# Optimization experiments

Measured on AMD Instinct MI355X. Metric: run time of the kernel, lower is better.

Reference implementation:

```python
"""One inference step of a hybrid diffusion / flow-matching backbone (context-as-prefix, adaLN).

Each of the DEPTH layers runs three token mixers in parallel on the same RMS-normalised,
adaLN-modulated input, all fed by ONE combined input projection:
  A) 2-D neighbourhood attention over the latent grid (8 heads x 64) with a learned per-head
     relative-position bias; latent queries additionally attend to ALL context keys in the same softmax.
  B) multi-scale pooling mixer (4 channel groups, centred mean windows 2/4/8/16, minus token).
  C) Conformer convolution module (GLU -> depthwise conv width 31 -> LayerNorm -> swish).
Each branch is projected to D_MODEL, merged with per-channel sigmoid gates (from the input), then one
output projection; gated residual; then a SwiGLU FFN sub-layer; one final RMSNorm.
Context tokens use c_ctx for modulation and only see context tokens; latent tokens use c.

Inputs:
  x_prompt (BATCH, SEQ, D_MODEL)        context tokens of new requests (group i)
  x_sample (DEC_BATCH, DEC_SEQ, D_MODEL) noisy latent tokens (group ii), grid width GRID_W
  cache_k, cache_v (DEC_BATCH, DEPTH, PAST_LEN, NA_HEADS, NA_HEAD_DIM) cached context keys / values
  c (DEC_BATCH, D_MODEL) conditioning vectors; c_ctx (D_MODEL,) learned context conditioning
  followed by the per-layer weights (stacked over DEPTH) and final_g.
Output tuple:
  (y_prompt (BATCH, SEQ, D_MODEL),
   y_sample (DEC_BATCH, DEC_SEQ, D_MODEL),
   new_k (BATCH, DEPTH, SEQ, NA_HEADS, NA_HEAD_DIM),
   new_v (BATCH, DEPTH, SEQ, NA_HEADS, NA_HEAD_DIM))
"""
import jax, jax.numpy as jnp
from jax import lax
import numpy as np

D_MODEL = 1024
BATCH = 16
SEQ = 256
DEPTH = 4
DEC_BATCH = 2
DEC_SEQ = 1024
PAST_LEN = 256

GRID_W = 64
NA_HEADS = 8
NA_HEAD_DIM = D_MODEL // 16
NA_WIDTH = NA_HEADS * NA_HEAD_DIM
NA_KH = 8
NA_KW = 16
POOL_WINDOWS = (2, 4, 8, 16)
POOL_GROUPS = 4
POOL_WIDTH = D_MODEL // 4
POOL_GROUP_DIM = POOL_WIDTH // POOL_GROUPS
CONV_WIDTH = D_MODEL // 4
CONV_K = 31
N_BRANCH = 3
N_IN = 3 * NA_WIDTH + POOL_WIDTH + 2 * CONV_WIDTH + N_BRANCH * D_MODEL
FFN_HIDDEN = ((8 * D_MODEL + 3 * 256 - 1) // (3 * 256)) * 256
N_MOD = 6
EPS = 1e-6
NEG_INF = -1e30


def _rmsnorm(x, g):
    xf = x.astype(jnp.float32)
    y = xf * lax.rsqrt(jnp.mean(xf * xf, axis=-1, keepdims=True) + EPS)
    return (y * g.astype(jnp.float32)).astype(x.dtype)


def _layernorm(x, g, b):
    xf = x.astype(jnp.float32)
    mu = jnp.mean(xf, axis=-1, keepdims=True)
    xc = xf - mu
    y = xc * lax.rsqrt(jnp.mean(xc * xc, axis=-1, keepdims=True) + EPS)
    return (y * g.astype(jnp.float32) + b.astype(jnp.float32)).astype(x.dtype)


def _modulation(cond, w_mod, b_mod):
    m = jax.nn.silu(cond) @ w_mod + b_mod
    return jnp.split(m[:, None, :], N_MOD, axis=-1)


def _split_in(u):
    B, L, _ = u.shape
    bounds = np.cumsum([NA_WIDTH, NA_WIDTH, NA_WIDTH, POOL_WIDTH, 2 * CONV_WIDTH]).tolist()
    q, k, v, p_in, c_in, g_in = jnp.split(u, bounds, axis=-1)
    shp = (B, L, NA_HEADS, NA_HEAD_DIM)
    return q.reshape(shp), k.reshape(shp), v.reshape(shp), p_in, c_in, g_in


def _context_attention(q, k, v):
    B, L, H, dh = q.shape
    s = jnp.einsum('bqhd,bkhd->bhqk', q, k).astype(jnp.float32) * (dh ** -0.5)
    p = jax.nn.softmax(s, axis=-1).astype(v.dtype)
    return jnp.einsum('bhqk,bkhd->bqhd', p, v).reshape(B, L, H * dh)


def _neighbourhood_attention(q, k, v, k_ctx, v_ctx, rpb):
    B, L, H, dh = q.shape
    rows = L // GRID_W
    kh = min(NA_KH, rows)
    r = jnp.arange(rows)
    row_start = jnp.clip(r - kh // 2, 0, rows - kh)
    row_idx = row_start[:, None] + jnp.arange(kh)[None, :]
    c = jnp.arange(GRID_W)
    col_start = jnp.clip(c - NA_KW // 2, 0, GRID_W - NA_KW)
    col_in = (c[None, :] >= col_start[:, None]) & (c[None, :] < col_start[:, None] + NA_KW)
    qg = q.reshape(B, rows, GRID_W, H, dh)
    kg = k.reshape(B, rows, GRID_W, H, dh)[:, row_idx]
    vg = v.reshape(B, rows, GRID_W, H, dh)[:, row_idx]
    scale = dh ** -0.5
    s_loc = jnp.einsum('brqhd,brjkhd->bhrqjk', qg, kg).astype(jnp.float32) * scale
    ri = (row_idx - r[:, None]) + NA_KH - 1
    ci = jnp.clip(c[None, :] - c[:, None], -(NA_KW - 1), NA_KW - 1) + NA_KW - 1
    bias = rpb[:, ri[:, None, :, None], ci[None, :, None, :]]
    s_loc = jnp.where(col_in[None, None, None, :, None, :],
                      s_loc + bias[None].astype(jnp.float32), NEG_INF)
    s_ctx = jnp.einsum('brqhd,bchd->bhrqc', qg, k_ctx).astype(jnp.float32) * scale
    n_loc = kh * GRID_W
    s = jnp.concatenate([s_loc.reshape(B, H, rows, GRID_W, n_loc), s_ctx], axis=-1)
    p = jax.nn.softmax(s, axis=-1)
    p_loc = p[..., :n_loc].reshape(B, H, rows, GRID_W, kh, GRID_W).astype(v.dtype)
    p_ctx = p[..., n_loc:].astype(v.dtype)
    o = (jnp.einsum('bhrqjk,brjkhd->brqhd', p_loc, vg)
         + jnp.einsum('bhrqc,bchd->brqhd', p_ctx, v_ctx))
    return o.reshape(B, L, H * dh)


def _pool_mixer(p_in, w_pool, pool_scale):
    B, L, C = p_in.shape
    pf = p_in.astype(jnp.float32)
    cs = jnp.concatenate([jnp.zeros((B, 1, C), jnp.float32), lax.cumsum(pf, axis=1)], axis=1)
    t = jnp.arange(L)
    outs = []
    for g, w in enumerate(POOL_WINDOWS):
        lo = jnp.clip(t - w // 2, 0, L)
        hi = jnp.clip(t - w // 2 + w, 0, L)
        seg = cs[:, :, g * POOL_GROUP_DIM:(g + 1) * POOL_GROUP_DIM]
        cnt = (hi - lo).astype(jnp.float32)[None, :, None]
        outs.append((seg[:, hi] - seg[:, lo]) / cnt)
    pooled = (jnp.concatenate(outs, axis=-1) - pf).astype(p_in.dtype)
    y = jnp.einsum('blgc,gcd->blgd', pooled.reshape(B, L, POOL_GROUPS, POOL_GROUP_DIM), w_pool)
    return y.reshape(B, L, POOL_WIDTH) * pool_scale


def _conv_mixer(c_in, w_dw, b_dw, conv_norm_g, conv_norm_b):
    a, g = jnp.split(c_in, 2, axis=-1)
    h = a * jax.nn.sigmoid(g)
    h = lax.conv_general_dilated(h, w_dw[:, None, :], window_strides=(1,),
                                 padding=[(CONV_K // 2, CONV_K // 2)],
                                 dimension_numbers=('NWC', 'WIO', 'NWC'),
                                 feature_group_count=CONV_WIDTH) + b_dw
    h = _layernorm(h, conv_norm_g, conv_norm_b)
    return jax.nn.silu(h)


def _layer(x, mod, k_ctx, v_ctx, norm1_g, norm2_g, w_in, b_gate, rpb, w_oa, w_pool, pool_scale,
           w_ob, w_dw, b_dw, conv_norm_g, conv_norm_b, w_oc, w_out, w_gu, w_down):
    shift1, scale1, gate1, shift2, scale2, gate2 = mod
    B, L, D = x.shape
    h = _rmsnorm(x, norm1_g) * (1 + scale1) + shift1
    u = h @ w_in
    q, k, v, p_in, c_in, g_in = _split_in(u)
    if k_ctx is None:
        y_a = _context_attention(q, k, v)
        kv_out = (k, v)
    else:
        y_a = _neighbourhood_attention(q, k, v, k_ctx, v_ctx, rpb)
        kv_out = None
    y_a = y_a @ w_oa
    y_b = _pool_mixer(p_in, w_pool, pool_scale) @ w_ob
    y_c = _conv_mixer(c_in, w_dw, b_dw, conv_norm_g, conv_norm_b) @ w_oc
    gates = jax.nn.sigmoid(g_in + b_gate).reshape(B, L, N_BRANCH, D)
    merged = gates[:, :, 0] * y_a + gates[:, :, 1] * y_b + gates[:, :, 2] * y_c
    x = x + gate1 * (merged @ w_out)
    h2 = _rmsnorm(x, norm2_g) * (1 + scale2) + shift2
    a, b = jnp.split(h2 @ w_gu, 2, axis=-1)
    x = x + gate2 * ((jax.nn.silu(a) * b) @ w_down)
    return x, kv_out


def setup_inputs(seed: int = 0) -> dict:
    key = jax.random.key(seed)
    ks = jax.random.split(key, 32)

    def nrm(k, shape, scale):
        return scale * jax.random.normal(k, shape, jnp.float32)

    D = D_MODEL
    kv_shape = (DEC_BATCH, DEPTH, PAST_LEN, NA_HEADS, NA_HEAD_DIM)
    return {
        "x_prompt": nrm(ks[0], (BATCH, SEQ, D), 1.0),
        "x_sample": nrm(ks[1], (DEC_BATCH, DEC_SEQ, D), 1.0),
        "cache_k": nrm(ks[2], kv_shape, 1.0),
        "cache_v": nrm(ks[3], kv_shape, 1.0),
        "c": nrm(ks[4], (DEC_BATCH, D), 1.0),
        "c_ctx": nrm(ks[5], (D,), 1.0),
        "w_mod": nrm(ks[6], (DEPTH, D, N_MOD * D), 0.5 * D ** -0.5),
        "b_mod": nrm(ks[7], (DEPTH, N_MOD * D), 0.02),
        "norm1_g": 1.0 + nrm(ks[8], (DEPTH, D), 0.05),
        "norm2_g": 1.0 + nrm(ks[9], (DEPTH, D), 0.05),
        "w_in": nrm(ks[10], (DEPTH, D, N_IN), D ** -0.5),
        "b_gate": nrm(ks[11], (DEPTH, N_BRANCH * D), 0.02),
        "rpb": nrm(ks[12], (DEPTH, NA_HEADS, 2 * NA_KH - 1, 2 * NA_KW - 1), 0.1),
        "w_oa": nrm(ks[13], (DEPTH, NA_WIDTH, D), NA_WIDTH ** -0.5),
        "w_pool": nrm(ks[14], (DEPTH, POOL_GROUPS, POOL_GROUP_DIM, POOL_GROUP_DIM), POOL_GROUP_DIM ** -0.5),
        "pool_scale": 1.0 + nrm(ks[15], (DEPTH, POOL_WIDTH), 0.05),
        "w_ob": nrm(ks[16], (DEPTH, POOL_WIDTH, D), POOL_WIDTH ** -0.5),
        "w_dw": nrm(ks[17], (DEPTH, CONV_K, CONV_WIDTH), CONV_K ** -0.5),
        "b_dw": nrm(ks[18], (DEPTH, CONV_WIDTH), 0.02),
        "conv_norm_g": 1.0 + nrm(ks[19], (DEPTH, CONV_WIDTH), 0.05),
        "conv_norm_b": nrm(ks[20], (DEPTH, CONV_WIDTH), 0.02),
        "w_oc": nrm(ks[21], (DEPTH, CONV_WIDTH, D), CONV_WIDTH ** -0.5),
        "w_out": nrm(ks[22], (DEPTH, D, D), D ** -0.5),
        "w_gu": nrm(ks[23], (DEPTH, D, 2 * FFN_HIDDEN), D ** -0.5),
        "w_down": nrm(ks[24], (DEPTH, FFN_HIDDEN, D), FFN_HIDDEN ** -0.5),
        "final_g": 1.0 + nrm(ks[25], (D,), 0.05),
    }


def reference(x_prompt, x_sample, cache_k, cache_v, c, c_ctx, w_mod, b_mod, norm1_g, norm2_g,
              w_in, b_gate, rpb, w_oa, w_pool, pool_scale, w_ob, w_dw, b_dw, conv_norm_g,
              conv_norm_b, w_oc, w_out, w_gu, w_down, final_g):
    xp = x_prompt
    xs = x_sample
    ks_out, vs_out = [], []
    for l in range(DEPTH):
        prm = dict(norm1_g=norm1_g[l], norm2_g=norm2_g[l], w_in=w_in[l], b_gate=b_gate[l],
                   rpb=rpb[l], w_oa=w_oa[l], w_pool=w_pool[l], pool_scale=pool_scale[l],
                   w_ob=w_ob[l], w_dw=w_dw[l], b_dw=b_dw[l], conv_norm_g=conv_norm_g[l],
                   conv_norm_b=conv_norm_b[l], w_oc=w_oc[l], w_out=w_out[l], w_gu=w_gu[l],
                   w_down=w_down[l])
        mod_ctx = _modulation(c_ctx[None, :], w_mod[l], b_mod[l])
        mod_lat = _modulation(c, w_mod[l], b_mod[l])
        xp, kv = _layer(xp, mod_ctx, None, None, **prm)
        xs, _ = _layer(xs, mod_lat, cache_k[:, l], cache_v[:, l], **prm)
        ks_out.append(kv[0])
        vs_out.append(kv[1])
    y_prompt = _rmsnorm(xp, final_g)
    y_sample = _rmsnorm(xs, final_g)
    new_k = jnp.stack(ks_out, axis=1)
    new_v = jnp.stack(vs_out, axis=1)
    return (y_prompt, y_sample, new_k, new_v)
```

## Files before the change

kernel.hip:

```cpp
#include <hip/hip_runtime.h>
#include <cstdio>
#include <cstdint>

#ifndef MK_PER_PHASE
#define MK_PER_PHASE 0
#endif

#ifndef MK_REPEAT
#define MK_REPEAT 0
#endif
#define MK_REPS(bit) ((MK_REPEAT >> (bit)) & 1 ? 2 : 1)
#ifndef MK_VAR
#define MK_VAR 0
#endif

constexpr int D = 1024, MP = 4096, MS = 2048, M = MP + MS, DEPTH = 4;
constexpr int NIN = 5376, FFN = 2816, NGU = 2 * FFN, NMOD = 6 * D;
constexpr int NAW = 512, PW = 256, CW = 256, CONVK = 31;
constexpr float EPS = 1e-6f;
constexpr float LOG2E = 1.4426950408889634f;
constexpr float QSCALE = 0.125f * LOG2E;

constexpr size_t MiB = 1u << 20;
constexpr size_t WS_CTL = 0, CTL_ZERO_BYTES = 5 * MiB / 4;
// ... 146 lines not shown
            const char* a1 = cA + (size_t)(t + 1) * kstep;
            const char* a2 = last ? nA : cA + (size_t)(t + 2) * kstep; const char* b2 = last ? nB : cB + (size_t)(t + 2) * kstep;
            const char* a3 = a2 + kstep; const char* b3 = b2 + kstep;
            PG8_LDB(B0, 0, 0); PG8_LDB(B1, 0, 1); PG8_SCHED; PG8_LDA(At, 0, 0); PG8_STAGE(PG8_SA(1, 1), a1 + hstepA, voffA);
            PG8_WAIT_V(8); PG8_WAIT_L(0); PG8_BAR; if (do0) { PG8_MMA(0, 0, At, B0); PG8_MMA(0, 1, At, B1); } PG8_BAR; PG8_SCHED;
            PG8_LDA(At, 0, 1); PG8_STAGE(PG8_SB(0, 0), b2, voffB); PG8_STAGE(PG8_SB(0, 1), b2 + hstepB, voffB); PG8_STAGE(PG8_SA(0, 0), a2, voffA);
            PG8_WAIT_V(8); PG8_WAIT_L(0); PG8_BAR; if (do1) { PG8_MMA(1, 0, At, B0); PG8_MMA(1, 1, At, B1); } PG8_BAR; PG8_SCHED;
            PG8_LDB(B0, 1, 0); PG8_LDB(B1, 1, 1); PG8_SCHED; PG8_LDA(At, 1, 0); PG8_STAGE(PG8_SA(0, 1), a2 + hstepA, voffA);
            PG8_WAIT_V(8); PG8_WAIT_L(0); PG8_BAR; if (do0) { PG8_MMA(0, 0, At, B0); PG8_MMA(0, 1, At, B1); } PG8_BAR; PG8_SCHED;
            PG8_LDA(At, 1, 1); PG8_STAGE(PG8_SB(1, 0), b3, voffB); PG8_STAGE(PG8_SB(1, 1), b3 + hstepB, voffB); PG8_STAGE(PG8_SA(1, 0), a3, voffA);
            PG8_WAIT_V(8); PG8_WAIT_L(0); PG8_BAR; if (do1) { PG8_MMA(1, 0, At, B0); PG8_MMA(1, 1, At, B1); } PG8_BAR; PG8_SCHED;
        }
        if (wr == 0) PG8_BAR;
        E(acc, cur, wr, wc, fr, fq);
        if (!has_next) break;
#pragma unroll
        for (int a = 0; a < 2; ++a)
#pragma unroll
            for (int b = 0; b < 2; ++b)
#pragma unroll
                for (int m = 0; m < 4; ++m)
#pragma unroll
                    for (int n = 0; n < 2; ++n) acc[a][b][m][n] = (f32x4){0.f, 0.f, 0.f, 0.f};
        cur = nxt; cA = nA; cB = nB; ++ui;
        if (wr == 1) PG8_BAR;
    }
    PG8_WAIT_V(0);
    PG8_BAR;
#undef PG8_SA
#undef PG8_SB
#undef PG8_STAGE
#undef PG8_LDA
#undef PG8_LDB
#undef PG8_MMA
#undef PG8_WAIT_V
#undef PG8_WAIT_L
#undef PG8_BAR
#undef PG8_SCHED
}
}

typedef f32x4 Acc[2][2][4][2];

struct EpiIn {
    const float* rss; const float* c1; const float* bgate;
    bf16_t *Q, *K, *Vt, *Pin, *Cin, *G; float *outk, *outv;
    __device__ __forceinline__ void operator()(const Acc& acc, const pg8::Unit& u, int wr, int wc, int fr, int fq) const {
        const int pn = u.pn, pm = u.pm, mr = mod_row_of_pm(pm);
        const int cb = pn * 256 + wc * 32 + 8 * fq;
        f32x4 cv[2][2];
#pragma unroll
        for (int bj = 0; bj < 2; ++bj)
#pragma unroll
            for (int n = 0; n < 2; ++n) cv[bj][n] = *(const f32x4*)(c1 + (size_t)mr * NIN + cb + bj * 128 + 4 * n);
        float rinvs[2][4];
#pragma unroll
        for (int ai = 0; ai < 2; ++ai)
#pragma unroll
            for (int m = 0; m < 4; ++m) rinvs[ai][m] = rss[pm * 256 + ai * 128 + wr * 64 + m * 16 + fr];
#pragma unroll
        for (int ai = 0; ai < 2; ++ai)
#pragma unroll
            for (int m = 0; m < 4; ++m) {
                const int row = pm * 256 + ai * 128 + wr * 64 + m * 16 + fr;
                const float rinv = 1.0f / sqrtf(rinvs[ai][m] * (1.0f / D) + EPS);
#pragma unroll
                for (int bj = 0; bj < 2; ++bj) {
                    const int col = cb + bj * 128;
                    f32x4 v0 = acc[ai][bj][m][0] * rinv + cv[bj][0], v1 = acc[ai][bj][m][1] * rinv + cv[bj][1];
                    if (pn < 2) {
                        *(u32x4*)(Q + (size_t)row * NAW + col) = pk8(v0 * QSCALE, v1 * QSCALE);
                    } else if (pn < 4) {
                        const int c = col - 512;
                        *(u32x4*)(K + (size_t)row * NAW + c) = pk8(v0, v1);
                        if (pm < 16) { float* o = outk + ((size_t)(pm * DEPTH * 256 + (row & 255))) * 512 + c; __builtin_nontemporal_store(v0, (f32x4*)o); __builtin_nontemporal_store(v1, (f32x4*)(o + 4)); }
                    } else if (pn < 6) {
                        const int c = col - 1024, h = c >> 6, d = c & 63;
                        if (pm < 16) { float* o = outv + ((size_t)(pm * DEPTH * 256 + (row & 255))) * 512 + c; __builtin_nontemporal_store(v0, (f32x4*)o); __builtin_nontemporal_store(v1, (f32x4*)(o + 4)); }
                        bf16_t* vb; int L;
                        if (pm < 16) { L = 256; vb = Vt + ((size_t)((pm * 8 + h) * 64 + d)) * 256 + pos_of_key(row & 255); }
                        else { const int rs = row - MP, bs = rs >> 10; L = 1024; vb = Vt + VT_SAMPLE_OFF + ((size_t)((bs * 8 + h) * 64 + d)) * 1024 + pos_of_key(rs & 1023); }
                        const u32x4 w = pk8(v0, v1);
                        vb[0] = (bf16_t)(w.x & 0xffff); vb[(size_t)L] = (bf16_t)(w.x >> 16); vb[(size_t)2 * L] = (bf16_t)(w.y & 0xffff); vb[(size_t)3 * L] = (bf16_t)(w.y >> 16);
                        vb[(size_t)4 * L] = (bf16_t)(w.z & 0xffff); vb[(size_t)5 * L] = (bf16_t)(w.z >> 16); vb[(size_t)6 * L] = (bf16_t)(w.w & 0xffff); vb[(size_t)7 * L] = (bf16_t)(w.w >> 16);
                    } else if (pn == 6) {
                        *(u32x4*)(Pin + (size_t)row * PW + (col - 1536)) = pk8(v0, v1);
                    } else if (pn < 9) {
                        *(u32x4*)(Cin + (size_t)row * 512 + (col - 1792)) = pk8(v0, v1);
                    } else {
                        v0 += *(const f32x4*)(bgate + (col - 2304)); v1 += *(const f32x4*)(bgate + (col - 2304) + 4);
#pragma unroll
                        for (int e = 0; e < 4; ++e) { v0[e] = sigmoidf_(v0[e]); v1[e] = sigmoidf_(v1[e]); }
                        *(u32x4*)(G + (size_t)row * 3072 + (col - 2304)) = pk8(v0, v1);
                    }
                }
                asm volatile("" ::: "memory");
            }
    }
};

struct EpiBranch {
    const bf16_t* G; float* mf; bf16_t* mb;
    __device__ __forceinline__ void operator()(const Acc& acc, const pg8::Unit& u, int wr, int wc, int fr, int fq) const {
        const int cb = u.pn * 256 + wc * 32 + 8 * fq, kind = u.kind;
#pragma unroll
        for (int ai = 0; ai < 2; ++ai)
#pragma unroll
            for (int m = 0; m < 4; ++m) {
                const int row = u.pm * 256 + ai * 128 + wr * 64 + m * 16 + fr;
#pragma unroll
                for (int bj = 0; bj < 2; ++bj) {
                    const int col = cb + bj * 128;
                    const u32x4 gw = *(const u32x4*)(G + (size_t)row * 3072 + kind * 1024 + col);
                    f32x4 v0 = acc[ai][bj][m][0], v1 = acc[ai][bj][m][1];
                    v0[0] *= bf_lo(gw.x); v0[1] *= bf_hi(gw.x); v0[2] *= bf_lo(gw.y); v0[3] *= bf_hi(gw.y);
                    v1[0] *= bf_lo(gw.z); v1[1] *= bf_hi(gw.z); v1[2] *= bf_lo(gw.w); v1[3] *= bf_hi(gw.w);
                    float* sp = mf + (size_t)row * D + col;
                    if (kind > 0) { v0 += *(const f32x4*)sp; v1 += *(const f32x4*)(sp + 4); }
                    if (kind < 2) { *(f32x4*)sp = v0; *(f32x4*)(sp + 4) = v1; }
                    else *(u32x4*)(mb + (size_t)row * D + col) = pk8(v0, v1);
                }
                asm volatile("" ::: "memory");
            }
    }
};

struct EpiRes {
    float* x; bf16_t* xg; const float* gate; const float* gsn; float* rssn;
    __device__ __forceinline__ void operator()(const Acc& acc, const pg8::Unit& u, int wr, int wc, int fr, int fq) const {
        const int mr = mod_row_of_pm(u.pm), cb = u.pn * 256 + wc * 32 + 8 * fq;
        float ss[2][4];
#pragma unroll
        for (int ai = 0; ai < 2; ++ai)
#pragma unroll
            for (int m = 0; m < 4; ++m) ss[ai][m] = 0.f;
#pragma unroll
        for (int bj = 0; bj < 2; ++bj) {
            const int col = cb + bj * 128;
            const f32x4 gt0 = *(const f32x4*)(gate + (size_t)mr * 6 * D + col), gt1 = *(const f32x4*)(gate + (size_t)mr * 6 * D + col + 4);
            const f32x4 gs0 = *(const f32x4*)(gsn + (size_t)mr * 6 * D + col), gs1 = *(const f32x4*)(gsn + (size_t)mr * 6 * D + col + 4);
#pragma unroll
            for (int ai = 0; ai < 2; ++ai)
#pragma unroll
// ... 88 lines not shown
        for (int n = 0; n < 2; ++n)
#pragma unroll
            for (int k = 0; k < 2; ++k) Bf[n][k] = *(const LAS bf16x8*)(sb + boffk[k] + n * 2048);
#pragma unroll
        for (int m = 0; m < 6; ++m)
#pragma unroll
            for (int k = 0; k < 2; ++k) At[m][k] = *(const LAS bf16x8*)(sb + aoffk[k] + m * 2048);
        G192_WAIT_L(0);
        __builtin_amdgcn_s_setprio(1);
#pragma unroll
        for (int m = 0; m < 6; ++m)
#pragma unroll
            for (int n = 0; n < 2; ++n)
#pragma unroll
                for (int k = 0; k < 2; ++k) acc[m][n] = __builtin_amdgcn_mfma_f32_16x16x32_bf16(Bf[n][k], At[m][k], acc[m][n], 0, 0, 0);
        __builtin_amdgcn_s_setprio(0);
        if (Epi::BRANCH) { if (t == 7 || t == 11 || t == nt - 1) E.seg(acc, tot, t == 7 ? 0 : (t == 11 ? 1 : 2), pm, pn, wr, wc, fr, fq); }
        if (t + 3 < nt) G192_WAIT_V(10); else if (t + 2 < nt) G192_WAIT_V(5); else G192_WAIT_V(0);
        __builtin_amdgcn_s_barrier();
    }
    E(Epi::BRANCH ? tot : acc, pm, pn, wr, wc, fr, fq);
#undef G192_STAGE
#undef G192_WAIT_V
#undef G192_WAIT_L
}
}

struct EpiBranch192 {
    static constexpr bool BRANCH = true;
    const bf16_t* G; bf16_t* mb;
    __device__ __forceinline__ void seg(g192::Acc6& acc, g192::Acc6& tot, int kind, int pm, int pn, int wr, int wc, int fr, int fq) const {
        const int col = pn * 128 + wc * 32 + 8 * fq;
#pragma unroll
        for (int m = 0; m < 6; ++m) {
            const int row = pm * 192 + wr * 96 + m * 16 + fr;
            const u32x4 gw = *(const u32x4*)(G + (size_t)row * 3072 + kind * 1024 + col);
            f32x4 g0 = {bf_lo(gw.x), bf_hi(gw.x), bf_lo(gw.y), bf_hi(gw.y)}, g1 = {bf_lo(gw.z), bf_hi(gw.z), bf_lo(gw.w), bf_hi(gw.w)};
            tot[m][0] += g0 * acc[m][0]; tot[m][1] += g1 * acc[m][1];
            acc[m][0] = (f32x4){0.f, 0.f, 0.f, 0.f}; acc[m][1] = (f32x4){0.f, 0.f, 0.f, 0.f};
        }
    }
    __device__ __forceinline__ void operator()(const g192::Acc6& tot, int pm, int pn, int wr, int wc, int fr, int fq) const {
        const int col = pn * 128 + wc * 32 + 8 * fq;
#pragma unroll
        for (int m = 0; m < 6; ++m) { const int row = pm * 192 + wr * 96 + m * 16 + fr; *(u32x4*)(mb + (size_t)row * D + col) = pk8(tot[m][0], tot[m][1]); }
    }
};
struct EpiRes192 {
    static constexpr bool BRANCH = false;
    float* x; bf16_t* xg; const float* gate; const float* gsn; float* rssn;
    __device__ __forceinline__ void seg(g192::Acc6&, g192::Acc6&, int, int, int, int, int, int, int) const {}
    __device__ __forceinline__ void operator()(const g192::Acc6& acc, int pm, int pn, int wr, int wc, int fr, int fq) const {
        const int col = pn * 128 + wc * 32 + 8 * fq;
#pragma unroll
        for (int h = 0; h < 2; ++h) {
            f32x4 xv[3][2], gt[3][2], gs[3][2];
#pragma unroll
            for (int q = 0; q < 3; ++q) {
                const int row = pm * 192 + wr * 96 + (3 * h + q) * 16 + fr;
                const int mr = row < MP ? 0 : 1 + ((row - MP) >> 10);
                const float* gp = gate + (size_t)mr * 6 * D + col; const float* sp = gsn + (size_t)mr * 6 * D + col; const float* xp = x + (size_t)row * D + col;
                xv[q][0] = *(const f32x4*)xp; xv[q][1] = *(const f32x4*)(xp + 4);
                gt[q][0] = *(const f32x4*)gp; gt[q][1] = *(const f32x4*)(gp + 4); gs[q][0] = *(const f32x4*)sp; gs[q][1] = *(const f32x4*)(sp + 4);
            }
#pragma unroll
            for (int q = 0; q < 3; ++q) {
                const int m = 3 * h + q, row = pm * 192 + wr * 96 + m * 16 + fr;
                float* xp = x + (size_t)row * D + col;
                const f32x4 x0 = xv[q][0] + gt[q][0] * acc[m][0], x1 = xv[q][1] + gt[q][1] * acc[m][1];
                *(f32x4*)xp = x0; *(f32x4*)(xp + 4) = x1;
                float ss = (x0[0] * x0[0] + x0[1] * x0[1]) + (x0[2] * x0[2] + x0[3] * x0[3]) + (x1[0] * x1[0] + x1[1] * x1[1]) + (x1[2] * x1[2] + x1[3] * x1[3]);
                *(u32x4*)(xg + (size_t)row * D + col) = pk8(x0 * gs[q][0], x1 * gs[q][1]);
                ss += __shfl_xor(ss, 16); ss += __shfl_xor(ss, 32);
                if (fq == 0) atomicAdd(rssn + row, ss);
            }
            asm volatile("" ::: "memory");
        }
    }
};

struct AttnState { f32x16 o0, o1; float m, l; };
struct KVFrag { bf16x8 k[4], v[2][2]; };
__device__ __forceinline__ void attn_load(KVFrag& f, const bf16_t* kptr  , const bf16_t* vptr  , int vstride32  ) {
#pragma unroll
    for (int s = 0; s < 4; ++s) f.k[s] = *(const bf16x8*)(kptr + 16 * s);
#pragma unroll
    for (int dt = 0; dt < 2; ++dt)
#pragma unroll
        for (int ks = 0; ks < 2; ++ks) f.v[dt][ks] = *(const bf16x8*)(vptr + (size_t)dt * vstride32 + 16 * ks);
}
__device__ __forceinline__ void attn_tile(AttnState& st, const bf16x8 (&qf)[4], const KVFrag& f, bool local, const LAS float* rl, int cq, int cs, int ck0  ) {
    f32x16 s = {0.f, 0.f, 0.f, 0.f, 0.f, 0.f, 0.f, 0.f, 0.f, 0.f, 0.f, 0.f, 0.f, 0.f, 0.f, 0.f};
#pragma unroll
    for (int k = 0; k < 4; ++k) s = __builtin_amdgcn_mfma_f32_32x32x16_bf16(f.k[k], qf[k], s, 0, 0, 0);
    if (local) {
        const LAS float* rb = rl + (ck0 - cq + 15);
        const int d0 = ck0 - cs;
#pragma unroll
        for (int i = 0; i < 16; ++i) {
            const int o = (i & 3) + 8 * (i >> 2);
            const bool ok = (unsigned)(d0 + o) < 16u;
            s[i] = ok ? s[i] + rb[o] : -1e30f;
        }
    }
    float mx = fmaxf(fmaxf(s[0], s[1]), fmaxf(s[2], s[3]));
#pragma unroll
    for (int i = 4; i < 16; i += 4) mx = fmaxf(mx, fmaxf(fmaxf(s[i], s[i + 1]), fmaxf(s[i + 2], s[i + 3])));
    mx = fmaxf(mx, __shfl_xor(mx, 32));
    const float mo = st.m, mn = fmaxf(mo, mx);
    st.m = mn;
    float ls = 0.f;
#pragma unroll
    for (int i = 0; i < 16; ++i) { const float p = __builtin_amdgcn_exp2f(s[i] - mn); s[i] = p; ls += p; }
    if (__builtin_amdgcn_ballot_w64(mn > mo) != 0ull) {
        const float alpha = __builtin_amdgcn_exp2f(mo - mn);
        st.l *= alpha;
#pragma unroll
        for (int i = 0; i < 16; ++i) { st.o0[i] *= alpha; st.o1[i] *= alpha; }
    }
    st.l += ls;
    u32x4 w0, w1;
    w0.x = pk2(s[0], s[1]); w0.y = pk2(s[2], s[3]); w0.z = pk2(s[4], s[5]); w0.w = pk2(s[6], s[7]);
    w1.x = pk2(s[8], s[9]); w1.y = pk2(s[10], s[11]); w1.z = pk2(s[12], s[13]); w1.w = pk2(s[14], s[15]);
    const bf16x8 p0 = __builtin_bit_cast(bf16x8, w0), p1 = __builtin_bit_cast(bf16x8, w1);
    st.o0 = __builtin_amdgcn_mfma_f32_32x32x16_bf16(f.v[0][0], p0, st.o0, 0, 0, 0);
    st.o0 = __builtin_amdgcn_mfma_f32_32x32x16_bf16(f.v[0][1], p1, st.o0, 0, 0, 0);
    st.o1 = __builtin_amdgcn_mfma_f32_32x32x16_bf16(f.v[1][0], p0, st.o1, 0, 0, 0);
    st.o1 = __builtin_amdgcn_mfma_f32_32x32x16_bf16(f.v[1][1], p1, st.o1, 0, 0, 0);
}
// ... 270 lines not shown
}

constexpr int TP_PITCH = 65, TP_BYTES = 64 * TP_PITCH * 4;
template <bool WITH_C, bool GU_PERM>
__device__ __forceinline__ void transpose_item(const float* W, int N, bf16_t* WT, int ldt, int kcol0, LAS float* scr, int item, int lane,
                                               const float* shraw  , const float* shb  , float* csum  ) {
    const int nblk = N / 64, kb = item / nblk, nb = item % nblk, k0 = 64 * kb, n0 = 64 * nb;
    {
        const int r4 = lane >> 4, c4 = lane & 15;
        f32x4 v[16];
#pragma unroll
        for (int i = 0; i < 16; ++i) v[i] = __builtin_nontemporal_load((const f32x4*)(W + (size_t)(k0 + 4 * i + r4) * N + n0 + 4 * c4));
#pragma unroll
        for (int i = 0; i < 16; ++i) { LAS float* p = scr + (4 * i + r4) * TP_PITCH + 4 * c4; p[0] = v[i][0]; p[1] = v[i][1]; p[2] = v[i][2]; p[3] = v[i][3]; }
    }
    const int c = lane & 7, nn = lane >> 3;
    f32x4 sh[3][2];
    if (WITH_C) {
#pragma unroll
        for (int r = 0; r < 3; ++r)
#pragma unroll
            for (int h = 0; h < 2; ++h) sh[r][h] = *(const f32x4*)(shraw + (size_t)r * NMOD + k0 + 8 * c + 4 * h) + *(const f32x4*)(shb + k0 + 8 * c + 4 * h);
    }
    LDS_WAIT(); asm volatile("" ::: "memory");
#pragma unroll
    for (int j = 0; j < 8; ++j) {
        const int n = 8 * j + nn; const LAS float* s = scr + (8 * c) * TP_PITCH + n;
        float w[8];
#pragma unroll
        for (int q = 0; q < 8; ++q) w[q] = s[q * TP_PITCH];
        u32x4 o; o.x = pk2(w[0], w[1]); o.y = pk2(w[2], w[3]); o.z = pk2(w[4], w[5]); o.w = pk2(w[6], w[7]);
        int nrow = n0 + n;
        if (GU_PERM) nrow = nrow < FFN ? ((nrow >> 7) * 256 + (nrow & 127)) : (((nrow - FFN) >> 7) * 256 + 128 + ((nrow - FFN) & 127));
        *(u32x4*)(WT + (size_t)nrow * ldt + kcol0 + k0 + 8 * c) = o;
        if (WITH_C) {
            float d0 = 0.f, d1 = 0.f, d2 = 0.f;
#pragma unroll
            for (int q = 0; q < 8; ++q) { d0 += sh[0][q >> 2][q & 3] * w[q]; d1 += sh[1][q >> 2][q & 3] * w[q]; d2 += sh[2][q >> 2][q & 3] * w[q]; }
#pragma unroll
            for (int x = 1; x < 8; x <<= 1) { d0 += __shfl_xor(d0, x); d1 += __shfl_xor(d1, x); d2 += __shfl_xor(d2, x); }
            if (c == 0) { atomicAdd(csum + n0 + n, d0); atomicAdd(csum + N + n0 + n, d1); atomicAdd(csum + 2 * N + n0 + n, d2); }
        }
    }
    LDS_WAIT(); asm volatile("" ::: "memory");
}

constexpr int NWAVES = 8;
constexpr int I_IN = 16 * (NIN / 64), I_GU = 16 * (NGU / 64), I_DN = (FFN / 64) * 16, I_OUT = 16 * 16, I_OA = 8 * 16, I_OC = 4 * 16;
constexpr int I_LAYER = I_IN + I_GU + I_DN + I_OUT + I_OA + I_OC;
#ifndef MK_TAIL
#define MK_TAIL I_LAYER
#endif
constexpr int I_TAIL = MK_TAIL, I_HEAD = I_LAYER - I_TAIL;
#define TRANSPOSE_LAYER_ITEM(l_, r0_, scr_, lane_) do { const int tl_ = (l_); int tr_ = (r0_); \
        const float* shraw1_ = MODRAW + (size_t)(tl_ * 3) * NMOD; const float* shraw2_ = MODRAW + (size_t)(tl_ * 3) * NMOD + 3 * D; \
        if (tr_ < I_IN) { transpose_item<true, false>(w_in + (size_t)tl_ * D * NIN, NIN, WIN + (size_t)tl_ * NIN * D, D, 0, scr_, tr_, lane_, shraw1_, b_mod + (size_t)tl_ * NMOD, C1 + (size_t)(tl_ * 3) * NIN); break; } tr_ -= I_IN; \
        if (tr_ < I_GU) { transpose_item<true, true>(w_gu + (size_t)tl_ * D * NGU, NGU, WGU + (size_t)tl_ * NGU * D, D, 0, scr_, tr_, lane_, shraw2_, b_mod + (size_t)tl_ * NMOD + 3 * D, C2 + (size_t)(tl_ * 3) * NGU); break; } tr_ -= I_GU; \
        if (tr_ < I_DN) { transpose_item<false, false>(w_down + (size_t)tl_ * FFN * D, D, WDN + (size_t)tl_ * D * FFN, FFN, 0, scr_, tr_, lane_, nullptr, nullptr, nullptr); break; } tr_ -= I_DN; \
        if (tr_ < I_OUT) { transpose_item<false, false>(w_out + (size_t)tl_ * D * D, D, WOUT + (size_t)tl_ * D * D, D, 0, scr_, tr_, lane_, nullptr, nullptr, nullptr); break; } tr_ -= I_OUT; \
        if (tr_ < I_OA) { transpose_item<false, false>(w_oa + (size_t)tl_ * NAW * D, D, WBR + (size_t)tl_ * D * D, D, 0, scr_, tr_, lane_, nullptr, nullptr, nullptr); break; } tr_ -= I_OA; \
        transpose_item<false, false>(w_oc + (size_t)tl_ * CW * D, D, WBR + (size_t)tl_ * D * D, D, 768, scr_, tr_, lane_, nullptr, nullptr, nullptr); } while (0)
constexpr int LDS_BYTES = 163840;
static_assert(8 * TP_BYTES <= LDS_BYTES, "LDS map");
constexpr int NPHASE = 2 + 6 * DEPTH + 1;

struct Args {
    const float* in[26]; float* out; unsigned char* ws; int ph_lo, ph_hi;
};

__global__ void __launch_bounds__(NWAVES * 64, 2) fwd_kernel(Args args) {
    extern __shared__ __attribute__((aligned(16))) unsigned char lds_raw[];
    LAS unsigned char* lds = (LAS unsigned char*)lds_raw;
    const int tid = threadIdx.x, lane = tid & 63, wave = __builtin_amdgcn_readfirstlane(tid >> 6);
    const int G = gridDim.x, bx = blockIdx.x;
    const int vcu = (G % 8 == 0) ? (bx % 8) * (G / 8) + bx / 8 : bx;
    const int gw = vcu * NWAVES + wave, NGW = G * NWAVES;
    unsigned char* ws = args.ws;
    float* ctlf = (float*)(ws + WS_CTL);
    const float* x_prompt = args.in[0]; const float* x_sample = args.in[1]; const float* cache_k = args.in[2]; const float* cache_v = args.in[3];
    const float* cvec = args.in[4]; const float* c_ctx = args.in[5]; const float* w_mod = args.in[6]; const float* b_mod = args.in[7];
    const float* norm1_g = args.in[8]; const float* norm2_g = args.in[9]; const float* w_in = args.in[10]; const float* b_gate = args.in[11];
    const float* rpb = args.in[12]; const float* w_oa = args.in[13]; const float* w_pool = args.in[14]; const float* pool_scale = args.in[15];
    const float* w_ob = args.in[16]; const float* w_dw = args.in[17]; const float* b_dw = args.in[18]; const float* conv_norm_g = args.in[19];
    const float* conv_norm_b = args.in[20]; const float* w_oc = args.in[21]; const float* w_out = args.in[22]; const float* w_gu = args.in[23];
    const float* w_down = args.in[24]; const float* final_g = args.in[25];
    float* MODRAW = ctlf + CF_MODRAW; float* C1 = ctlf + CF_C1; float* C2 = ctlf + CF_C2; float* RSS = ctlf + CF_RSS;
    float* MODT = (float*)(ws + WS_MODT);
    bf16_t* WIN = (bf16_t*)(ws + WS_WIN); bf16_t* WGU = (bf16_t*)(ws + WS_WGU); bf16_t* WDN = (bf16_t*)(ws + WS_WDN); bf16_t* WBR = (bf16_t*)(ws + WS_WBR); bf16_t* WOUT = (bf16_t*)(ws + WS_WOUT);
    float* X = (float*)(ws + WS_X); bf16_t* XG = (bf16_t*)(ws + WS_XG);
    bf16_t* Qb = (bf16_t*)(ws + WS_Q); bf16_t* Kb = (bf16_t*)(ws + WS_K); bf16_t* VT = (bf16_t*)(ws + WS_VT); bf16_t* KC = (bf16_t*)(ws + WS_KC); bf16_t* VTC = (bf16_t*)(ws + WS_VTC);
    bf16_t* PIN = (bf16_t*)(ws + WS_PIN); bf16_t* CIN = (bf16_t*)(ws + WS_CIN); bf16_t* GT = (bf16_t*)(ws + WS_G); bf16_t* ABR = (bf16_t*)(ws + WS_ABR);
    float* MF = (float*)(ws + WS_MF); bf16_t* MB = (bf16_t*)(ws + WS_MB); bf16_t* ACT = (bf16_t*)(ws + WS_ACT);

#if !MK_PER_PHASE
    XcdBarrier bar = xcd_barrier_post((unsigned*)(ws + WS_CTL) + CW_BAR);
#define GRID_BAR() xcd_barrier(bar)
#else
#define GRID_BAR() do {} while (0)
#endif
    const int lo = args.ph_lo, hi = args.ph_hi;
#define IN(k) (lo <= (k) && (k) < hi)
#define SEAM(k) do { if (IN(k) && IN((k) + 1)) GRID_BAR(); } while (0)

    for (int rep_ = 0; rep_ < MK_REPS(4); ++rep_) { if (rep_) GRID_BAR();
    float* MODRAW_W = rep_ ? MF : MODRAW; float* C1_W = rep_ ? MF + DEPTH * 3 * NMOD : C1; float* C2_W = rep_ ? MF + DEPTH * 3 * (NMOD + NIN) : C2;
    if (IN(0)) {
// ... 103 lines not shown
            {
                const int q = it & 3, which = (it >> 2) % 6, lr = it / 24, l = lr / 3, col = q * 256 + 4 * lane;
                const float* mraw = MODRAW + (size_t)lr * NMOD; const float* bm = b_mod + (size_t)l * NMOD;
                f32x4 v;
                if (which == 0) v = *(const f32x4*)(norm1_g + (size_t)l * D + col) * (*(const f32x4*)(mraw + D + col) + *(const f32x4*)(bm + D + col) + 1.0f);
                else if (which == 1) v = *(const f32x4*)(mraw + col) + *(const f32x4*)(bm + col);
                else if (which == 2) v = *(const f32x4*)(mraw + 2 * D + col) + *(const f32x4*)(bm + 2 * D + col);
                else if (which == 3) v = *(const f32x4*)(norm2_g + (size_t)l * D + col) * (*(const f32x4*)(mraw + 4 * D + col) + *(const f32x4*)(bm + 4 * D + col) + 1.0f);
                else if (which == 4) v = *(const f32x4*)(mraw + 3 * D + col) + *(const f32x4*)(bm + 3 * D + col);
                else v = *(const f32x4*)(mraw + 5 * D + col) + *(const f32x4*)(bm + 5 * D + col);
                *(f32x4*)(MODT + ((size_t)lr * 6 + which) * D + col) = v;
            }
        }
        LDS_WAIT(); __syncthreads();
    }
    }
    SEAM(1);

    for (int l = 0; l < DEPTH; ++l) {
        const int p0 = 2 + 6 * l;
        const float* modt_l = MODT + (size_t)l * 3 * 6 * D;
        for (int rep_ = 0; rep_ < MK_REPS(0); ++rep_) { if (rep_) GRID_BAR();
        if (IN(p0)) {
            pg8::Gemm g{XG, WIN + (size_t)l * NIN * D, D, D};
            pg8::TileOrder S; S.init(M, NIN, D, G, bx);
            EpiIn E{RSS + (size_t)(2 * l) * M, C1 + (size_t)(l * 3) * NIN, b_gate + (size_t)l * 3072, Qb, Kb, VT, PIN, CIN, GT,
                    args.out + OUT_K + (size_t)l * 256 * 512, args.out + OUT_V + (size_t)l * 256 * 512};
            pg8::gemm_phase<EpiIn, pg8::TileOrder>(lds, g, S, E);
        }
        }
        SEAM(p0);
        for (int rep_ = 0; rep_ < MK_REPS(1); ++rep_) { if (rep_) GRID_BAR();
        if (IN(p0 + 1)) {
            AttnPtrs AP{Qb, Kb, VT, KC + (size_t)l * 2 * 256 * 512, VTC + (size_t)l * 2 * 8 * 64 * 256, ABR};
            PcPtrs PP{PIN, CIN, w_dw + (size_t)l * CONVK * CW, b_dw + (size_t)l * CW, conv_norm_g + (size_t)l * CW, conv_norm_b + (size_t)l * CW, ABR};
            int lane_p = lane; asm volatile("" : "+v"(lane_p));
            if (vcu < 128) {
                LAS float* rpl = (LAS float*)(lds + 1024); LAS float* parts = (LAS float*)(lds + 16384);
                LAS unsigned char* kl = lds + 53248; LAS unsigned char* vl = kl + PA_K_BYTES;
                const float* rpb_l = rpb + (size_t)l * 8 * 15 * 31;
                for (int i = wave * 64 + lane_p; i < 8 * 15 * 31; i += NWAVES * 64) rpl[i] = rpb_l[i] * LOG2E;
                if (!(rep_ && MK_VAR == 1)) attn_sample_block(AP, kl, vl, rpl, parts, vcu, wave, lane_p);
                { const int pu = vcu * NWAVES + wave; if (pu < 768 && !(rep_ && (MK_VAR == 4 || MK_VAR == 5))) pool_unit(PP, pu, lane_p); }
            } else {
                LAS float* wl = (LAS float*)lds; LAS unsigned char* kl = lds + 49152; LAS unsigned char* vl = kl + PA_K_BYTES;
                const int bh = vcu - 128;
                for (int i = wave * 64 + lane_p; i < 47 * CW / 4; i += NWAVES * 64) { const int j = i / (CW / 4) - 7;
                    *(LAS f32x4*)(wl + 4 * i) = (j >= 0 && j < CONVK) ? *(const f32x4*)(PP.wdw + 4 * (i - 7 * (CW / 4))) : (f32x4){0.f, 0.f, 0.f, 0.f}; }
                { StageRegs R; attn_stage_load(R, AP.K + (size_t)((bh >> 3) * 256) * NAW + (bh & 7) * 64, AP.Vt + (size_t)(bh * 64) * 256, 256, 256, wave * 64 + lane_p); attn_stage_store(R, 256, kl, vl, wave * 64 + lane_p); }
                LDS_WAIT(); __syncthreads();
                if (!(rep_ && (MK_VAR == 2 || MK_VAR == 5))) attn_prompt_lds(AP, kl, vl, bh, wave, lane_p);
                { const int it = bh * NWAVES + wave;
                    if (it < 768) { if (!(rep_ && (MK_VAR == 3 || MK_VAR == 5))) conv_unit(PP, wl, it, lane_p); } }
            }
            __syncthreads();
        }
        }
        SEAM(p0 + 1);
        const int t192 = (bx & 7) * 32 + (bx >> 3), pm192 = t192 >> 3, pn192 = t192 & 7;
        const bool has192 = (G == 256);
        for (int rep_ = 0; rep_ < MK_REPS(2); ++rep_) { if (rep_) GRID_BAR();
        if (IN(p0 + 2)) {
            EpiBranch192 E{GT, MB};
            if (has192) g192::gemm<EpiBranch192>(lds, ABR, D, WBR + (size_t)l * D * D, D, pm192, pn192, 16, E);
        }
        }
        SEAM(p0 + 2);
        for (int rep_ = 0; rep_ < MK_REPS(5); ++rep_) { if (rep_) GRID_BAR();
        if (IN(p0 + 3)) {
            EpiRes192 E{rep_ ? MF : X, rep_ ? ACT : XG, modt_l + 2 * D, modt_l + 3 * D, rep_ ? (float*)ABR : RSS + (size_t)(2 * l + 1) * M};
            if (has192) g192::gemm<EpiRes192>(lds, MB, D, WOUT + (size_t)l * D * D, D, pm192, pn192, 16, E);
        }
        }
        SEAM(p0 + 3);
        for (int rep_ = 0; rep_ < MK_REPS(3); ++rep_) { if (rep_) GRID_BAR();
        if (IN(p0 + 4)) {
            pg8::Gemm g{XG, WGU + (size_t)l * NGU * D, D, D};
            pg8::TileOrderGU S; S.init(M, NGU, D, G, bx);
            EpiGU E{RSS + (size_t)(2 * l + 1) * M, C2 + (size_t)(l * 3) * NGU, ACT};
            pg8::gemm_phase<EpiGU, pg8::TileOrderGU>(lds, g, S, E);
            if (I_TAIL > 0 && l + 1 < DEPTH && G == 256 && bx >= 32) {
                int lane_b = lane; asm volatile("" : "+v"(lane_b));
                LAS float* scr = (LAS float*)(lds + wave * TP_BYTES);
#pragma unroll 1
                for (int r = I_HEAD + (bx - 32) * NWAVES + wave; r < I_LAYER; r += 224 * NWAVES) TRANSPOSE_LAYER_ITEM(l + 1, r, scr, lane_b);
                LDS_WAIT(); __syncthreads();
            }
        }
        }
        SEAM(p0 + 4);
        for (int rep_ = 0; rep_ < MK_REPS(6); ++rep_) { if (rep_) GRID_BAR();
        if (IN(p0 + 5)) {
            EpiRes192 E{rep_ ? MF : X, rep_ ? MB : XG, modt_l + 5 * D, MODT + (size_t)((l + 1) % DEPTH) * 3 * 6 * D, rep_ ? (float*)ABR : RSS + (size_t)(2 * l + 2) * M};
            if (has192) g192::gemm<EpiRes192>(lds, ACT, FFN, WDN + (size_t)l * D * FFN, FFN, pm192, pn192, FFN / 64, E);
        }
        }
        SEAM(p0 + 5);
    }
    if (IN(NPHASE - 1)) {
        for (int row = gw; row < M; row += NGW) {
            const float rinv = 1.0f / sqrtf(RSS[(size_t)8 * M + row] * (1.0f / D) + EPS);
#pragma unroll
            for (int j = 0; j < 4; ++j) {
                const int col = 256 * j + 4 * lane;
                const f32x4 v = *(const f32x4*)(X + (size_t)row * D + col) * rinv * *(const f32x4*)(final_g + col);
                __builtin_nontemporal_store(v, (f32x4*)(args.out + OUT_Y + (size_t)row * D + col));
            }
        }
    }
#undef IN
#undef SEAM
}

extern "C" void kernel_launch(void* const* d_in, const int* in_sizes, int n_in, void* d_out, int out_size, void* d_ws, size_t ws_size, hipStream_t stream) {
    static int grid = 0;
    if (grid == 0) {
        if (n_in != 26 || ws_size < WS_END) { fprintf(stderr, "kernel_launch: expected 26 inputs and >= %zu bytes of workspace; got %d, %zu\n", (size_t)WS_END, n_in, ws_size); grid = -1; return; }
        int dev = 0, cus = 0;
        if (hipGetDevice(&dev) != hipSuccess || hipDeviceGetAttribute(&cus, hipDeviceAttributeMultiprocessorCount, dev) != hipSuccess) { grid = -1; return; }
        if (hipFuncSetAttribute((const void*)fwd_kernel, hipFuncAttributeMaxDynamicSharedMemorySize, LDS_BYTES) != hipSuccess) { fprintf(stderr, "kernel_launch: hipFuncSetAttribute failed\n"); grid = -1; return; }
        (void)hipGetLastError();
        grid = cus;
    }
    if (grid < 0) return;
    (void)hipMemsetAsync((char*)d_ws + WS_CTL, 0, CTL_ZERO_BYTES, stream);
    Args a{};
    for (int i = 0; i < 26; ++i) a.in[i] = (const float*)d_in[i];
    a.out = (float*)d_out; a.ws = (unsigned char*)d_ws;
#if MK_PER_PHASE
    for (int p = 0; p < NPHASE; ++p) { a.ph_lo = p; a.ph_hi = p + 1; hipLaunchKernelGGL(fwd_kernel, dim3(grid), dim3(NWAVES * 64), LDS_BYTES, stream, a); }
#else
    a.ph_lo = 0; a.ph_hi = NPHASE;
    hipLaunchKernelGGL(fwd_kernel, dim3(grid), dim3(NWAVES * 64), LDS_BYTES, stream, a);
#endif
}
```

Baseline: 1.327 ms.

## Move part of next-layer weight transpose into mixer phase; flatten residual epilogue loads

The last I_MIX items of the next layer's weight transpose/prep work move out of the GU-GEMM phase tail and into the mixer phase. There they run on the prompt-attention/conv blocks with bh>=96 after their own work finishes, so the cross-phase load is rebalanced. The residual epilogue now issues all six row-groups' loads up front instead of in two halves of three, which adds register pressure in exchange for more memory-level parallelism. The gate bias add is also folded into the per-column constant load, so it happens once per column set rather than inside the row loop.

```diff
diff --git a/kernel.hip b/kernel.hip
--- a/kernel.hip
+++ b/kernel.hip
@@ -222,7 +222,8 @@
 #pragma unroll
         for (int bj = 0; bj < 2; ++bj)
 #pragma unroll
-            for (int n = 0; n < 2; ++n) cv[bj][n] = *(const f32x4*)(c1 + (size_t)mr * NIN + cb + bj * 128 + 4 * n);
+            for (int n = 0; n < 2; ++n) { cv[bj][n] = *(const f32x4*)(c1 + (size_t)mr * NIN + cb + bj * 128 + 4 * n);
+                if (pn >= 9) cv[bj][n] += *(const f32x4*)(bgate + (cb - 2304) + bj * 128 + 4 * n); }
         float rinvs[2][4];
 #pragma unroll
         for (int ai = 0; ai < 2; ++ai)
@@ -258,7 +259,6 @@
                     } else if (pn < 9) {
                         *(u32x4*)(Cin + (size_t)row * 512 + (col - 1792)) = pk8(v0, v1);
                     } else {
-                        v0 += *(const f32x4*)(bgate + (col - 2304)); v1 += *(const f32x4*)(bgate + (col - 2304) + 4);
 #pragma unroll
                         for (int e = 0; e < 4; ++e) { v0[e] = sigmoidf_(v0[e]); v1[e] = sigmoidf_(v1[e]); }
                         *(u32x4*)(G + (size_t)row * 3072 + (col - 2304)) = pk8(v0, v1);
@@ -453,29 +453,25 @@
     __device__ __forceinline__ void seg(g192::Acc6&, g192::Acc6&, int, int, int, int, int, int, int) const {}
     __device__ __forceinline__ void operator()(const g192::Acc6& acc, int pm, int pn, int wr, int wc, int fr, int fq) const {
         const int col = pn * 128 + wc * 32 + 8 * fq;
-#pragma unroll
-        for (int h = 0; h < 2; ++h) {
-            f32x4 xv[3][2], gt[3][2], gs[3][2];
-#pragma unroll
-            for (int q = 0; q < 3; ++q) {
-                const int row = pm * 192 + wr * 96 + (3 * h + q) * 16 + fr;
-                const int mr = row < MP ? 0 : 1 + ((row - MP) >> 10);
-                const float* gp = gate + (size_t)mr * 6 * D + col; const float* sp = gsn + (size_t)mr * 6 * D + col; const float* xp = x + (size_t)row * D + col;
-                xv[q][0] = *(const f32x4*)xp; xv[q][1] = *(const f32x4*)(xp + 4);
-                gt[q][0] = *(const f32x4*)gp; gt[q][1] = *(const f32x4*)(gp + 4); gs[q][0] = *(const f32x4*)sp; gs[q][1] = *(const f32x4*)(sp + 4);
-            }
-#pragma unroll
-            for (int q = 0; q < 3; ++q) {
-                const int m = 3 * h + q, row = pm * 192 + wr * 96 + m * 16 + fr;
-                float* xp = x + (size_t)row * D + col;
-                const f32x4 x0 = xv[q][0] + gt[q][0] * acc[m][0], x1 = xv[q][1] + gt[q][1] * acc[m][1];
-                *(f32x4*)xp = x0; *(f32x4*)(xp + 4) = x1;
-                float ss = (x0[0] * x0[0] + x0[1] * x0[1]) + (x0[2] * x0[2] + x0[3] * x0[3]) + (x1[0] * x1[0] + x1[1] * x1[1]) + (x1[2] * x1[2] + x1[3] * x1[3]);
-                *(u32x4*)(xg + (size_t)row * D + col) = pk8(x0 * gs[q][0], x1 * gs[q][1]);
-                ss += __shfl_xor(ss, 16); ss += __shfl_xor(ss, 32);
-                if (fq == 0) atomicAdd(rssn + row, ss);
-            }
-            asm volatile("" ::: "memory");
+        f32x4 xv[6][2], gt[6][2], gs[6][2];
+#pragma unroll
+        for (int m = 0; m < 6; ++m) {
+            const int row = pm * 192 + wr * 96 + m * 16 + fr;
+            const int mr = row < MP ? 0 : 1 + ((row - MP) >> 10);
+            const float* gp = gate + (size_t)mr * 6 * D + col; const float* sp = gsn + (size_t)mr * 6 * D + col; const float* xp = x + (size_t)row * D + col;
+            xv[m][0] = *(const f32x4*)xp; xv[m][1] = *(const f32x4*)(xp + 4);
+            gt[m][0] = *(const f32x4*)gp; gt[m][1] = *(const f32x4*)(gp + 4); gs[m][0] = *(const f32x4*)sp; gs[m][1] = *(const f32x4*)(sp + 4);
+        }
+#pragma unroll
+        for (int m = 0; m < 6; ++m) {
+            const int row = pm * 192 + wr * 96 + m * 16 + fr;
+            float* xp = x + (size_t)row * D + col;
+            const f32x4 x0 = xv[m][0] + gt[m][0] * acc[m][0], x1 = xv[m][1] + gt[m][1] * acc[m][1];
+            *(f32x4*)xp = x0; *(f32x4*)(xp + 4) = x1;
+            float ss = (x0[0] * x0[0] + x0[1] * x0[1]) + (x0[2] * x0[2] + x0[3] * x0[3]) + (x1[0] * x1[0] + x1[1] * x1[1]) + (x1[2] * x1[2] + x1[3] * x1[3]);
+            *(u32x4*)(xg + (size_t)row * D + col) = pk8(x0 * gs[m][0], x1 * gs[m][1]);
+            ss += __shfl_xor(ss, 16); ss += __shfl_xor(ss, 32);
+            if (fq == 0) atomicAdd(rssn + row, ss);
         }
     }
 };
@@ -852,6 +848,7 @@
 #define MK_TAIL I_LAYER
 #endif
 constexpr int I_TAIL = MK_TAIL, I_HEAD = I_LAYER - I_TAIL;
+constexpr int I_MIX = (I_TAIL >= 512) ? 512 : 0;
 #define TRANSPOSE_LAYER_ITEM(l_, r0_, scr_, lane_) do { const int tl_ = (l_); int tr_ = (r0_); \
         const float* shraw1_ = MODRAW + (size_t)(tl_ * 3) * NMOD; const float* shraw2_ = MODRAW + (size_t)(tl_ * 3) * NMOD + 3 * D; \
         if (tr_ < I_IN) { transpose_item<true, false>(w_in + (size_t)tl_ * D * NIN, NIN, WIN + (size_t)tl_ * NIN * D, D, 0, scr_, tr_, lane_, shraw1_, b_mod + (size_t)tl_ * NMOD, C1 + (size_t)(tl_ * 3) * NIN); break; } tr_ -= I_IN; \
@@ -1061,6 +1058,13 @@
                 if (!(rep_ && (MK_VAR == 2 || MK_VAR == 5))) attn_prompt_lds(AP, kl, vl, bh, wave, lane_p);
                 { const int it = bh * NWAVES + wave;
                     if (it < 768) { if (!(rep_ && (MK_VAR == 3 || MK_VAR == 5))) conv_unit(PP, wl, it, lane_p); } }
+                if (I_MIX > 0 && bh >= 96 && l + 1 < DEPTH && !rep_) {
+                    __syncthreads();
+                    LAS float* scr = (LAS float*)(lds + wave * TP_BYTES);
+#pragma unroll 1
+                    for (int r = I_LAYER - I_MIX + (bh - 96) * NWAVES + wave; r < I_LAYER; r += 32 * NWAVES) TRANSPOSE_LAYER_ITEM(l + 1, r, scr, lane_p);
+                    LDS_WAIT();
+                }
             }
             __syncthreads();
         }
@@ -1092,7 +1096,7 @@
                 int lane_b = lane; asm volatile("" : "+v"(lane_b));
                 LAS float* scr = (LAS float*)(lds + wave * TP_BYTES);
 #pragma unroll 1
-                for (int r = I_HEAD + (bx - 32) * NWAVES + wave; r < I_LAYER; r += 224 * NWAVES) TRANSPOSE_LAYER_ITEM(l + 1, r, scr, lane_b);
+                for (int r = I_HEAD + (bx - 32) * NWAVES + wave; r < I_LAYER - I_MIX; r += 224 * NWAVES) TRANSPOSE_LAYER_ITEM(l + 1, r, scr, lane_b);
                 LDS_WAIT(); __syncthreads();
             }
         }
```

New measurement: 1.318 ms. About the same (-0.7%).
